# Performance work log

Measured on AMD Instinct MI355X. Metric: run time of the kernel, lower is better.

Reference implementation:

```python
import jax, jax.numpy as jnp
from jax import lax
import numpy as np

D_MODEL = 1024
BATCH = 2
SEQ = 8192
DEPTH = 4

HD = 64
QBLK = 128
A_GROUPS = 3
A_HEADS = 8
A_PATTERNS = ((128, 1), (512, 4), (2048, 16))
A_QKV_W = A_GROUPS * A_HEADS * HD
BRANCH_W = A_HEADS * HD
B_HEADS = 8
B_KV = 2
NSA_CMP_BLK = 32
NSA_CMP_STRIDE = 16
NSA_CMP_HIDDEN = 256
NSA_SEL_BLK = 64
NSA_N_SEL = 16
NSA_WINDOW = 512
C_HEADS = 8
C_KV = 2
C_WINDOW = 128
N_BRANCH = 3
DEEPNORM_ALPHA = (2 * DEPTH) ** 0.25
DEEPNORM_BETA = (8 * DEPTH) ** -0.25
LN_EPS = 1e-5
NEG = -1e30
FORCE_SCORE = 1e4
ATTN_SCALE = HD ** -0.5
IN_WIDTHS = (A_QKV_W, A_QKV_W, A_QKV_W, BRANCH_W,
             B_HEADS * HD, B_KV * HD, B_KV * HD, B_KV * HD, B_KV * HD, B_KV * HD, B_KV * HD,
             BRANCH_W, B_HEADS * 3,
             C_HEADS * HD, C_KV * HD, C_KV * HD, BRANCH_W,
             N_BRANCH * D_MODEL)
IN_COLS = sum(IN_WIDTHS)


def alibi_slopes(n):
    return 2.0 ** (-8.0 * jnp.arange(1, n + 1, dtype=jnp.float32) / n)


def layer_norm(x, g, b):
    xf = x.astype(jnp.float32)
    mu = jnp.mean(xf, axis=-1, keepdims=True)
    var = jnp.mean(jnp.square(xf - mu), axis=-1, keepdims=True)
    return ((xf - mu) * lax.rsqrt(var + LN_EPS) * g.astype(jnp.float32) + b.astype(jnp.float32)).astype(x.dtype)


def banded_attention(q, k, v, slopes, window, dist_scale, sinks=None):
    B, L, H, Dh = q.shape
    Hkv = k.shape[2]
    G = H // Hkv
    nblk = -(-L // QBLK)
    Lp = nblk * QBLK
    nb = -(-window // QBLK)
    pad = Lp - L
    qp = jnp.pad(q, ((0, 0), (0, pad), (0, 0), (0, 0))).reshape(B, nblk, QBLK, Hkv, G, Dh)
    kp = jnp.pad(k, ((0, 0), (nb * QBLK, pad), (0, 0), (0, 0))).reshape(B, nblk + nb, QBLK, Hkv, Dh)
    vp = jnp.pad(v, ((0, 0), (nb * QBLK, pad), (0, 0), (0, 0))).reshape(B, nblk + nb, QBLK, Hkv, Dh)
    kc = jnp.concatenate([kp[:, i:i + nblk] for i in range(nb + 1)], axis=2)
    vc = jnp.concatenate([vp[:, i:i + nblk] for i in range(nb + 1)], axis=2)
    C = (nb + 1) * QBLK
    qi = jnp.arange(QBLK)[:, None]
    ci = jnp.arange(C)[None, :]
    dist = qi - ci + nb * QBLK
    kpos = jnp.arange(nblk)[:, None, None] * QBLK + ci[None] - nb * QBLK
    valid = (dist >= 0)[None] & (dist <= window)[None] & (kpos >= 0)
    s = jnp.einsum('bnikgd,bnckd->bnkgic', qp.astype(jnp.float32), kc.astype(jnp.float32)) * ATTN_SCALE
    s = s - (slopes.reshape(Hkv, G)[:, :, None, None] * dist_scale) * dist.astype(jnp.float32)
    s = jnp.where(valid[None, :, None, None], s, NEG)
    lse = jax.nn.logsumexp(s, axis=-1)
    if sinks is not None:
        lse = jnp.logaddexp(lse, sinks.astype(jnp.float32).reshape(Hkv, G)[:, :, None])
    p = jnp.exp(s - lse[..., None])
    o = jnp.einsum('bnkgic,bnckd->bnikgd', p, vc.astype(jnp.float32))
    o = o.reshape(B, Lp, H, Dh)[:, :L].astype(q.dtype)
    lse = lse.transpose(0, 1, 4, 2, 3).reshape(B, Lp, H)[:, :L]
    return o, lse


def dilated_attention(q, k, v, slopes, window, dilation):
    B, S, H, Dh = q.shape
    r = dilation

    def fold(t):
        return t.reshape(B, S // r, r, t.shape[2], Dh).transpose(0, 2, 1, 3, 4).reshape(B * r, S // r, t.shape[2], Dh)

    o, lse = banded_attention(fold(q), fold(k), fold(v), slopes, window // r, r)
    o = o.reshape(B, r, S // r, H, Dh).transpose(0, 2, 1, 3, 4).reshape(B, S, H, Dh)
    lse = lse.reshape(B, r, S // r, H).transpose(0, 2, 1, 3).reshape(B, S, H)
    return o, lse


def nsa_compress(x, w1, w2, pos):
    B, S, Hkv, Dh = x.shape
    ch = x.reshape(B, S // NSA_CMP_STRIDE, NSA_CMP_STRIDE, Hkv, Dh)
    blocks = jnp.concatenate([ch[:, :-1], ch[:, 1:]], axis=2)
    blocks = blocks + pos[None, None, :, None, :]
    ncmp = blocks.shape[1]
    flat = blocks.transpose(0, 1, 3, 2, 4).reshape(B, ncmp, Hkv, NSA_CMP_BLK * Dh)
    return jax.nn.gelu(flat @ w1) @ w2


def nsa_compressed_and_selected(q, kc, vc, ks, vs, slopes):
    B, S, H, Dh = q.shape
    Hkv = ks.shape[2]
    G = H // Hkv
    ncmp = kc.shape[1]
    nsel = S // NSA_SEL_BLK
    n_pick = min(NSA_N_SEL, nsel)
    nblk = S // QBLK
    cmp_start = jnp.arange(ncmp) * NSA_CMP_STRIDE
    cmp_end = cmp_start + NSA_CMP_BLK - 1
    sel_start = jnp.arange(nsel) * NSA_SEL_BLK
    overlap = ((cmp_start[:, None] < sel_start[None, :] + NSA_SEL_BLK)
               & (cmp_start[:, None] + NSA_CMP_BLK > sel_start[None, :])).astype(jnp.float32)
    slopes_kg = slopes.reshape(Hkv, G)
    kcf = kc.astype(jnp.float32)
    vcf = vc.astype(jnp.float32)
    kT = ks.transpose(0, 2, 1, 3)
    vT = vs.transpose(0, 2, 1, 3)
    bidx = jnp.arange(B)[:, None, None, None]
    hidx = jnp.arange(Hkv)[None, :, None, None]
    jsel = jnp.arange(nsel)[None, :]
    qb = q.reshape(B, nblk, QBLK, Hkv, G, Dh).transpose(1, 0, 2, 3, 4, 5)

    def block(args):
        n, qn = args
        t = n * QBLK + jnp.arange(QBLK)
        qf = qn.astype(jnp.float32)
        s = jnp.einsum('bikgd,bjkd->bkgij', qf, kcf) * ATTN_SCALE
        dist = (t[:, None] - cmp_end[None, :]).astype(jnp.float32)
        valid = dist >= 0
        s = jnp.where(valid, s - slopes_kg[:, :, None, None] * dist, NEG)
        m = jnp.max(s, axis=-1, keepdims=True)
        e = jnp.where(valid, jnp.exp(s - m), 0.0)
        den = jnp.sum(e, axis=-1, keepdims=True)
        p = e / jnp.where(den > 0, den, 1.0)
        o_cmp = jnp.einsum('bkgij,bjkd->bikgd', p, vcf)
        imp = jnp.einsum('bkgij,js->bkis', p, overlap)
        cur = (t // NSA_SEL_BLK)[:, None]
        forced = (jsel == 0) | (jsel == cur) | (jsel == cur - 1)
        allowed = jsel <= cur
        score = jnp.where(forced, FORCE_SCORE, jnp.where(allowed, imp, -1.0))
        _, idx = lax.top_k(score, n_pick)
        pos = (idx[..., None] * NSA_SEL_BLK + jnp.arange(NSA_SEL_BLK)).reshape(B, Hkv, QBLK, n_pick * NSA_SEL_BLK)
        ksel = kT[bidx, hidx, pos].astype(jnp.float32)
        vsel = vT[bidx, hidx, pos].astype(jnp.float32)
        s2 = jnp.einsum('bikgd,bkitd->bkgit', qf, ksel) * ATTN_SCALE
        d2 = (t[None, None, :, None] - pos)[:, :, None]
        s2 = s2 - slopes_kg[None, :, :, None, None] * d2.astype(jnp.float32)
        s2 = jnp.where(d2 >= 0, s2, NEG)
        p2 = jax.nn.softmax(s2, axis=-1)
        o_sel = jnp.einsum('bkgit,bkitd->bikgd', p2, vsel)
        return o_cmp, o_sel

    o_cmp, o_sel = lax.map(block, (jnp.arange(nblk), qb))
    o_cmp = o_cmp.transpose(1, 0, 2, 3, 4, 5).reshape(B, S, H, Dh).astype(q.dtype)
    o_sel = o_sel.transpose(1, 0, 2, 3, 4, 5).reshape(B, S, H, Dh).astype(q.dtype)
    return o_cmp, o_sel


def setup_inputs(seed: int = 0) -> dict:
    key = jax.random.key(seed)
    ks = jax.random.split(key, 11)
    x = jax.random.normal(ks[0], (BATCH, SEQ, D_MODEL), jnp.float32)
    w_in = jax.random.normal(ks[1], (DEPTH, D_MODEL, IN_COLS), jnp.float32) * D_MODEL ** -0.5
    b_in = 0.02 * jax.random.normal(ks[2], (DEPTH, IN_COLS), jnp.float32)
    w_cmp1 = jax.random.normal(ks[3], (DEPTH, 2, NSA_CMP_BLK * HD, NSA_CMP_HIDDEN), jnp.float32) * (NSA_CMP_BLK * HD) ** -0.5
    w_cmp2 = jax.random.normal(ks[4], (DEPTH, 2, NSA_CMP_HIDDEN, HD), jnp.float32) * NSA_CMP_HIDDEN ** -0.5
    cmp_pos = 0.02 * jax.random.normal(ks[5], (DEPTH, 2, NSA_CMP_BLK, HD), jnp.float32)
    sinks = 0.5 * jax.random.normal(ks[6], (DEPTH, C_HEADS), jnp.float32)
    w_branch = jax.random.normal(ks[7], (DEPTH, N_BRANCH, BRANCH_W, D_MODEL), jnp.float32) * (BRANCH_W ** -0.5 * DEEPNORM_BETA)
    w_out = jax.random.normal(ks[8], (DEPTH, D_MODEL, D_MODEL), jnp.float32) * (D_MODEL ** -0.5 * DEEPNORM_BETA)
    ln_g = 1.0 + 0.02 * jax.random.normal(ks[9], (DEPTH, D_MODEL), jnp.float32)
    ln_b = 0.02 * jax.random.normal(ks[10], (DEPTH, D_MODEL), jnp.float32)
    return {"x": x, "w_in": w_in, "b_in": b_in, "w_cmp1": w_cmp1, "w_cmp2": w_cmp2,
            "cmp_pos": cmp_pos, "sinks": sinks, "w_branch": w_branch, "w_out": w_out,
            "ln_g": ln_g, "ln_b": ln_b}


def reference(x, w_in, b_in, w_cmp1, w_cmp2, cmp_pos, sinks, w_branch, w_out, ln_g, ln_b):
    B, S, _ = x.shape
    split_at = np.cumsum(IN_WIDTHS)[:-1].tolist()
    a_slopes = alibi_slopes(A_GROUPS * A_HEADS).reshape(A_GROUPS, A_HEADS)
    b_slopes = alibi_slopes(B_HEADS)
    c_slopes = alibi_slopes(C_HEADS)
    for l in range(DEPTH):
        h = x @ w_in[l] + b_in[l]
        (aq, ak, av, ag, bq, bck, bcv, bsk, bsv, bwk, bwv, bg, bgate,
         cq, ck, cv, cg, mg) = jnp.split(h, split_at, axis=-1)

        aq = aq.reshape(B, S, A_GROUPS, A_HEADS, HD)
        ak = ak.reshape(B, S, A_GROUPS, A_HEADS, HD)
        av = av.reshape(B, S, A_GROUPS, A_HEADS, HD)
        outs, lses = [], []
        for gi, (win, dil) in enumerate(A_PATTERNS):
            o, lse = dilated_attention(aq[:, :, gi], ak[:, :, gi], av[:, :, gi], a_slopes[gi], win, dil)
            outs.append(o)
            lses.append(lse)
        wts = jax.nn.softmax(jnp.stack(lses), axis=0)
        ya = jnp.sum(wts[..., None] * jnp.stack(outs).astype(jnp.float32), axis=0)
        ya = ya.reshape(B, S, BRANCH_W).astype(x.dtype) * jax.nn.silu(ag)

        bq4 = bq.reshape(B, S, B_HEADS, HD)
        kcmp = nsa_compress(bck.reshape(B, S, B_KV, HD), w_cmp1[l, 0], w_cmp2[l, 0], cmp_pos[l, 0])
        vcmp = nsa_compress(bcv.reshape(B, S, B_KV, HD), w_cmp1[l, 1], w_cmp2[l, 1], cmp_pos[l, 1])
        o_cmp, o_sel = nsa_compressed_and_selected(bq4, kcmp, vcmp, bsk.reshape(B, S, B_KV, HD),
                                                   bsv.reshape(B, S, B_KV, HD), b_slopes)
        o_win, _ = banded_attention(bq4, bwk.reshape(B, S, B_KV, HD), bwv.reshape(B, S, B_KV, HD),
                                    b_slopes, NSA_WINDOW - 1, 1)
        gts = jax.nn.sigmoid(bgate.reshape(B, S, B_HEADS, 3))
        yb = gts[..., 0:1] * o_cmp + gts[..., 1:2] * o_sel + gts[..., 2:3] * o_win
        yb = yb.reshape(B, S, BRANCH_W).astype(x.dtype) * jax.nn.silu(bg)

        o_c, _ = banded_attention(cq.reshape(B, S, C_HEADS, HD), ck.reshape(B, S, C_KV, HD),
                                  cv.reshape(B, S, C_KV, HD), c_slopes, C_WINDOW - 1, 1, sinks=sinks[l])
        yc = o_c.reshape(B, S, BRANCH_W).astype(x.dtype) * jax.nn.silu(cg)

        mg = jax.nn.sigmoid(mg.reshape(B, S, N_BRANCH, D_MODEL))
        merged = (mg[:, :, 0] * (ya @ w_branch[l, 0])
                  + mg[:, :, 1] * (yb @ w_branch[l, 1])
                  + mg[:, :, 2] * (yc @ w_branch[l, 2]))
        y = (merged @ w_out[l]).astype(x.dtype)

        x = layer_norm(DEEPNORM_ALPHA * x + y, ln_g[l], ln_b[l])
    return x
```

## Files before the change

### kernel.hip

```cpp
#include <hip/hip_runtime.h>
#include <hip/hip_cooperative_groups.h>
#include <cstdio>
#include <cstdint>
namespace cg = cooperative_groups;

typedef unsigned short u16;
typedef unsigned long long u64;
typedef __attribute__((ext_vector_type(8))) __bf16 bf16x8;
typedef __attribute__((ext_vector_type(2))) __bf16 bf16x2;
typedef __attribute__((ext_vector_type(4))) short s16x4;
typedef __attribute__((ext_vector_type(8))) short s16x8;
typedef __attribute__((ext_vector_type(2))) float f32x2;
typedef __attribute__((ext_vector_type(4))) float f32x4;
typedef __attribute__((ext_vector_type(16))) float f32x16;
typedef __attribute__((ext_vector_type(4))) unsigned u32x4;
typedef __attribute__((ext_vector_type(2))) unsigned u32x2;

constexpr int SEQ = 8192, NTOK = 16384, DM = 1024, DEPTH = 4;
constexpr int HC = 11392;
constexpr int C_AQ = 0, C_AK = 1536, C_AV = 3072, C_AG = 4608, C_BQ = 5120, C_BCK = 5632, C_BCV = 5760,
              C_BSK = 5888, C_BSV = 6016, C_BWK = 6144, C_BWV = 6272, C_BG = 6400, C_CQ = 6912, C_CK = 7424,
              C_CV = 7552, C_CG = 7680, C_MG = 8192, C_BGATE = 11264;
constexpr int IN_COLS = 11288;
constexpr float LOG2E = 1.4426950408889634f;
constexpr float C1 = 0.125f * LOG2E;
constexpr float NEGB = -1e30f;
constexpr float DN_ALPHA = 1.681792830507429f;
constexpr int LDT = 72;
constexpr int SMEM_BYTES = 73728;
constexpr int IMPS = 132;

struct Params {
  const float *x, *w_in, *b_in, *w_cmp1, *w_cmp2, *cmp_pos, *sinks, *w_branch, *w_out, *ln_g, *ln_b;
  float* out;
  u16 *xb, *wt_in, *w1t, *w2t, *wbt, *wot, *h, *oA, *owin, *y, *merged, *kcmp, *vcmp;
  float *bias, *lseA, *z;
  unsigned* ctr;
  unsigned* xbar;
};

__device__ __forceinline__ int tidx() {
  int t = threadIdx.x;
  asm volatile("" : "+v"(t));
  return t;
}
__device__ __forceinline__ float bf2f(u16 v) { return __uint_as_float(((unsigned)v) << 16); }
__device__ __forceinline__ unsigned pack2(float a, float b) {
  f32x2 f = {a, b};
  bf16x2 c = __builtin_convertvector(f, bf16x2);
  return __builtin_bit_cast(unsigned, c);
}
__device__ __forceinline__ u16 f2bf(float a) { return (u16)(pack2(a, 0.f) & 0xffffu); }
__device__ __forceinline__ float lo_f(unsigned v) { return __uint_as_float(v << 16); }
__device__ __forceinline__ float hi_f(unsigned v) { return __uint_as_float(v & 0xffff0000u); }
__device__ __forceinline__ float ex2(float x) { return __builtin_amdgcn_exp2f(x); }
__device__ __forceinline__ float sigmoidf_(float x) { return __builtin_amdgcn_rcpf(1.f + __expf(-x)); }
__device__ __forceinline__ float siluf_(float x) { return x * __builtin_amdgcn_rcpf(1.f + __expf(-x)); }
__device__ __forceinline__ float gelu_tanh(float x) {
  float u = 0.7978845608028654f * (x + 0.044715f * x * x * x);
  float t = 1.f - 2.f / (__expf(2.f * u) + 1.f);
  return 0.5f * x * (1.f + t);
}
__device__ __forceinline__ bf16x8 ld_frag(const u16* p) { return *reinterpret_cast<const bf16x8*>(p); }
__device__ __forceinline__ bf16x8 tr_frag(const u16* p0, const u16* p1) {
  s16x4 lo = __builtin_amdgcn_ds_read_tr16_b64_v4i16((__attribute__((address_space(3))) s16x4*)(p0));
  s16x4 hi = __builtin_amdgcn_ds_read_tr16_b64_v4i16((__attribute__((address_space(3))) s16x4*)(p1));
  s16x8 r = __builtin_shufflevector(lo, hi, 0, 1, 2, 3, 4, 5, 6, 7);
  return __builtin_bit_cast(bf16x8, r);
}
__device__ __forceinline__ f32x4 mfma16(bf16x8 a, bf16x8 b, f32x4 c) {
  return __builtin_amdgcn_mfma_f32_16x16x32_bf16(a, b, c, 0, 0, 0);
}
__device__ __forceinline__ f32x16 mfma32(bf16x8 a, bf16x8 b, f32x16 c) {
  return __builtin_amdgcn_mfma_f32_32x32x16_bf16(a, b, c, 0, 0, 0);
}


__device__ __forceinline__ int next_item(unsigned* ctr, int* slot) {
  __syncthreads();
  if (tidx() == 0) *slot = (int)atomicAdd(ctr, 1u);
  __syncthreads();
  return *slot;
}

__device__ __forceinline__ int src_col_in(int n) {
  return n < 6912 ? n : (n < 11264 ? n + 24 : (n < 11288 ? n - 11264 + 6912 : -1));
}
__device__ __forceinline__ void transpose_tile(const float* __restrict__ src, int Nsrc, u16* __restrict__ dst, int K, int n0, int k0,
                               bool perm, float* tile) {
  const int tx = tidx() & 63, ty = tidx() >> 6;
  const int n = n0 + tx;
// ... 19 lines not shown
    *reinterpret_cast<uint4*>(dst + (size_t)(n0 + nn) * K + k0 + kc * 8) = o;
  }
  __syncthreads();
}

__device__ __forceinline__ void phase_prep(const Params& p, char* smem) {
  float* tile = reinterpret_cast<float*>(smem);
  const int NT_IN = HC / 64;
  const int n_in = DEPTH * NT_IN * 8;
  const int n_c1 = 8 * 4 * 16;
  const int n_c2 = 8 * 1 * 2;
  const int n_br = 12 * 16 * 4;
  const int n_wo = 4 * 16 * 8;
  const int total = n_in + n_c1 + n_c2 + n_br + n_wo;
  for (int idx = blockIdx.x; idx < total; idx += gridDim.x) {
    int i = idx;
    if (i < n_in) {
      int l = i / (NT_IN * 8), r = i % (NT_IN * 8);
      int nt = r / 8, kt = r % 8;
      transpose_tile(p.w_in + (size_t)l * DM * IN_COLS, IN_COLS, p.wt_in + (size_t)l * HC * DM, DM, nt * 64, kt * 128,
                     true, tile);
      continue;
    }
    i -= n_in;
    if (i < n_c1) {
      int mtx = i / 64, r = i % 64;
      int nt = r / 16, kt = r % 16;
      transpose_tile(p.w_cmp1 + (size_t)mtx * 2048 * 256, 256, p.w1t + (size_t)mtx * 256 * 2048, 2048, nt * 64, kt * 128,
                     false, tile);
      continue;
    }
    i -= n_c1;
    if (i < n_c2) {
      int mtx = i / 2, kt = i % 2;
      transpose_tile(p.w_cmp2 + (size_t)mtx * 256 * 64, 64, p.w2t + (size_t)mtx * 64 * 256, 256, 0, kt * 128, false, tile);
      continue;
    }
    i -= n_c2;
    if (i < n_br) {
      int mtx = i / 64, r = i % 64;
      int nt = r / 4, kt = r % 4;
      transpose_tile(p.w_branch + (size_t)mtx * 512 * 1024, 1024, p.wbt + (size_t)mtx * 1024 * 512, 512, nt * 64, kt * 128,
                     false, tile);
      continue;
    }
    i -= n_br;
    {
      int mtx = i / 128, r = i % 128;
      int nt = r / 8, kt = r % 8;
      transpose_tile(p.w_out + (size_t)mtx * 1024 * 1024, 1024, p.wot + (size_t)mtx * 1024 * 1024, 1024, nt * 64, kt * 128,
                     false, tile);
    }
  }
  if (blockIdx.x == 0) p.ctr[tidx()] = 0u;
  const size_t nchunk = (size_t)NTOK * DM / 8;
  for (size_t c = (size_t)blockIdx.x * 256 + tidx(); c < nchunk; c += (size_t)gridDim.x * 256) {
    const float4* s = reinterpret_cast<const float4*>(p.x + c * 8);
    float4 a = s[0], b = s[1];
    uint4 o;
    o.x = pack2(a.x, a.y); o.y = pack2(a.z, a.w); o.z = pack2(b.x, b.y); o.w = pack2(b.z, b.w);
    *reinterpret_cast<uint4*>(p.xb + c * 8) = o;
  }
  for (int c = blockIdx.x * 256 + tidx(); c < DEPTH * HC; c += gridDim.x * 256) {
    int l = c / HC, n = c % HC;
    int sc = src_col_in(n);
    p.bias[c] = sc >= 0 ? p.b_in[(size_t)l * IN_COLS + sc] : 0.f;
  }
}

constexpr int GLD = 64;
constexpr int GSTAGE = 256 * GLD;
template <int NN>
__device__ __forceinline__ void gemm_mainloop(const u16* __restrict__ A, int lda, const u16* __restrict__ B, int ldb,
                                              int K, f32x4 (&acc)[4][NN], u16* smem16) {
  const int tid = tidx(), lane = tid & 63, w = tid >> 6, wm = w >> 1, wn = w & 1;
  const int lr = tid >> 3, lc = (tid & 7) * 8;
  const int wofs = lr * GLD + (((tid & 7) ^ (lr & 7)) * 8);
  const int rph0 = (((lane >> 4) ^ (lane & 7)) * 8);
  u32x4 ra[4], rb[NN];
  const u16* Ap = A + (size_t)lr * lda + lc;
  const u16* Bp = B + (size_t)lr * ldb + lc;
#pragma unroll
  for (int i = 0; i < 4; ++i) ra[i] = *reinterpret_cast<const u32x4*>(Ap + (size_t)(32 * i) * lda);
#pragma unroll
  for (int i = 0; i < NN; ++i) rb[i] = *reinterpret_cast<const u32x4*>(Bp + (size_t)(32 * i) * ldb);
  const int nk = K >> 6;
  {
    u16* sA = smem16;
    u16* sB = smem16 + 128 * GLD;
#pragma unroll
    for (int i = 0; i < 4; ++i) *reinterpret_cast<u32x4*>(sA + 32 * i * GLD + wofs) = ra[i];
#pragma unroll
    for (int i = 0; i < NN; ++i) *reinterpret_cast<u32x4*>(sB + 32 * i * GLD + wofs) = rb[i];
  }
  if (nk > 1) {
#pragma unroll
    for (int i = 0; i < 4; ++i) ra[i] = *reinterpret_cast<const u32x4*>(Ap + (size_t)(32 * i) * lda + 64);
#pragma unroll
    for (int i = 0; i < NN; ++i) rb[i] = *reinterpret_cast<const u32x4*>(Bp + (size_t)(32 * i) * ldb + 64);
  }
  __syncthreads();
  for (int kt = 0; kt < nk; ++kt) {
    const u16* sA = smem16 + (kt & 1) * GSTAGE;
    const u16* sB = sA + 128 * GLD;
#pragma unroll
    for (int kk = 0; kk < 2; ++kk) {
      const int ph = rph0 ^ (kk * 32);
// ... 217 lines not shown
#pragma unroll
          for (int m = 0; m < 4; ++m) {
            const int row = wm * 64 + m * 16 + (lane & 15);
            const uint2 gv = *reinterpret_cast<const uint2*>(s16 + row * LDCW + col);
            acc[m][n][0] *= 1.f + __expf(-lo_f(gv.x));
            acc[m][n][1] *= 1.f + __expf(-hi_f(gv.x));
            acc[m][n][2] *= 1.f + __expf(-lo_f(gv.y));
            acc[m][n][3] *= 1.f + __expf(-hi_f(gv.y));
          }
        }
        __syncthreads();
      }
    }
#pragma unroll
    for (int n = 0; n < 8; ++n) {
      const int col = wn * 128 + n * 16 + (lane >> 4) * 4;
#pragma unroll
      for (int m = 0; m < 4; ++m) {
        const int row = wm * 64 + m * 16 + (lane & 15);
        uint2 pk;
        pk.x = pack2(acc[m][n][0], acc[m][n][1]);
        pk.y = pack2(acc[m][n][2], acc[m][n][3]);
        *reinterpret_cast<uint2*>(s16 + row * LDCW + col) = pk;
      }
    }
    __syncthreads();
#pragma unroll
    for (int i = 0; i < 16; ++i) {
      const int id = tid + 256 * i;
      const int row = id >> 5, ch = id & 31;
      const u32x4 v = *reinterpret_cast<const u32x4*>(s16 + row * LDCW + ch * 8);
      *reinterpret_cast<u32x4*>(p.merged + (size_t)(m0 + row) * DM + n0 + ch * 8) = v;
    }
    __syncthreads();
  }
}

__device__ __forceinline__ void phase_gemm_out(const Params& p, int layer, char* smem) {
  u16* s16 = reinterpret_cast<u16*>(smem);
  const int tid = tidx(), lane = tid & 63, w = tid >> 6, wm = w >> 1, wn = w & 1;
  const float* xres = layer == 0 ? p.x : p.out;
  const int xcd = blockIdx.x & 7, loc = blockIdx.x >> 3, nxl = gridDim.x >> 3;
  const int per_st = (loc < 64 && loc < nxl) ? (64 - loc + nxl - 1) / nxl : 0;
  for (int u = 0; u < per_st; ++u) {
    const int j = loc + u * nxl;
    const int mt = xcd * 16 + (j & 15), nt = j >> 4;
    const int m0 = mt * 128, n0 = nt * 256;
    f32x4 acc[4][8];
#pragma unroll
    for (int m = 0; m < 4; ++m)
#pragma unroll
      for (int n = 0; n < 8; ++n) acc[m][n] = (f32x4){0.f, 0.f, 0.f, 0.f};
    gemm_mainloop_wide(p.merged + (size_t)m0 * DM, DM, p.wot + ((size_t)layer * 1024 + n0) * 1024, 1024, 1024, acc, s16);
    float* sF = reinterpret_cast<float*>(smem);
#pragma unroll 1
    for (int half = 0; half < 2; ++half) {
      if (wm == half) {
#pragma unroll
        for (int n = 0; n < 8; ++n) {
          const int col = wn * 128 + n * 16 + (lane >> 4) * 4;
#pragma unroll
          for (int m = 0; m < 4; ++m) {
            const int row = m * 16 + (lane & 15);
            *reinterpret_cast<f32x4*>(sF + row * 260 + col) = acc[m][n];
          }
        }
      }
      __syncthreads();
#pragma unroll
      for (int i = 0; i < 16; ++i) {
        const int id = tid + 256 * i;
        const int row = id >> 6, c4 = (id & 63) * 4;
        const f32x4 a = *reinterpret_cast<const f32x4*>(sF + row * 260 + c4);
        const size_t g = (size_t)(m0 + half * 64 + row) * DM + n0 + c4;
        const f32x4 xv = *reinterpret_cast<const f32x4*>(xres + g);
        f32x4 o;
        o.x = DN_ALPHA * xv.x + a.x;
        o.y = DN_ALPHA * xv.y + a.y;
        o.z = DN_ALPHA * xv.z + a.z;
        o.w = DN_ALPHA * xv.w + a.w;
        *reinterpret_cast<f32x4*>(p.z + g) = o;
      }
      __syncthreads();
    }
  }
}

__device__ __forceinline__ void phase_ln(const Params& p, int layer) {
  const int lane = tidx() & 63, w = tidx() >> 6;
  const float* g = p.ln_g + (size_t)layer * DM;
  const float* bb = p.ln_b + (size_t)layer * DM;
  for (int idx = blockIdx.x; idx < NTOK / 8; idx += gridDim.x) {
    float4 v[2][4];
#pragma unroll
    for (int r = 0; r < 2; ++r) {
      const float* zr = p.z + (size_t)(idx * 8 + w * 2 + r) * DM;
#pragma unroll
      for (int i = 0; i < 4; ++i) v[r][i] = *reinterpret_cast<const float4*>(zr + lane * 4 + 256 * i);
    }
#pragma unroll
    for (int r = 0; r < 2; ++r) {
      const int row = idx * 8 + w * 2 + r;
      float s = 0.f;
#pragma unroll
      for (int i = 0; i < 4; ++i) s += v[r][i].x + v[r][i].y + v[r][i].z + v[r][i].w;
#pragma unroll
      for (int o = 32; o >= 1; o >>= 1) s += __shfl_xor(s, o);
      const float mu = s * (1.f / DM);
      float q = 0.f;
#pragma unroll
      for (int i = 0; i < 4; ++i) {
        float a = v[r][i].x - mu, b = v[r][i].y - mu, c = v[r][i].z - mu, d = v[r][i].w - mu;
        q += a * a + b * b + c * c + d * d;
      }
#pragma unroll
      for (int o = 32; o >= 1; o >>= 1) q += __shfl_xor(q, o);
      const float rs = rsqrtf(q * (1.f / DM) + 1e-5f);
#pragma unroll
      for (int i = 0; i < 4; ++i) {
        const int c = lane * 4 + 256 * i;
        float4 gg = *reinterpret_cast<const float4*>(g + c);
        float4 be = *reinterpret_cast<const float4*>(bb + c);
        float4 o;
        o.x = (v[r][i].x - mu) * rs * gg.x + be.x;
        o.y = (v[r][i].y - mu) * rs * gg.y + be.y;
        o.z = (v[r][i].z - mu) * rs * gg.z + be.z;
        o.w = (v[r][i].w - mu) * rs * gg.w + be.w;
        *reinterpret_cast<float4*>(p.out + (size_t)row * DM + c) = o;
        if (layer < DEPTH - 1) {
          uint2 ob;
          ob.x = pack2(o.x, o.y); ob.y = pack2(o.z, o.w);
          *reinterpret_cast<uint2*>(p.xb + (size_t)row * DM + c) = ob;
        }
      }
    }
  }
// ... 190 lines not shown
    ldstage(w1, h1, q1, i + 3);
    compute();
    __syncthreads();
  }
  u16* sH = reinterpret_cast<u16*>(smem);
  u16* sW2 = sH + 32 * 264;
#pragma unroll
  for (int m = 0; m < 2; ++m)
#pragma unroll
    for (int n = 0; n < 4; ++n)
#pragma unroll
      for (int e = 0; e < 4; ++e) {
        int row = m * 16 + (lane >> 4) * 4 + e, col = w * 64 + n * 16 + (lane & 15);
        sH[row * 264 + col] = f2bf(gelu_tanh(acc[m][n][e]));
      }
#pragma unroll
  for (int j = 0; j < 8; ++j) {
    int id = tid + 256 * j;
    int row = id >> 5, ch = id & 31;
    uint4 v = *reinterpret_cast<const uint4*>(W2 + (size_t)row * 256 + ch * 8);
    *reinterpret_cast<uint4*>(sW2 + row * 264 + ch * 8) = v;
  }
  __syncthreads();
  f32x4 a2[2];
  a2[0] = (f32x4){0.f, 0.f, 0.f, 0.f};
  a2[1] = (f32x4){0.f, 0.f, 0.f, 0.f};
#pragma unroll
  for (int kk = 0; kk < 8; ++kk) {
    bf16x8 b = ld_frag(sW2 + (w * 16 + (lane & 15)) * 264 + kk * 32 + (lane >> 4) * 8);
#pragma unroll
    for (int m = 0; m < 2; ++m) {
      bf16x8 a = ld_frag(sH + (m * 16 + (lane & 15)) * 264 + kk * 32 + (lane >> 4) * 8);
      a2[m] = mfma16(a, b, a2[m]);
    }
  }
  u16* dst = kvsel ? p.vcmp : p.kcmp;
#pragma unroll
  for (int m = 0; m < 2; ++m)
#pragma unroll
    for (int e = 0; e < 4; ++e) {
      int row = m * 16 + (lane >> 4) * 4 + e, d = w * 16 + (lane & 15);
      int RR = tile * 32 + row;
      if ((RR & 511) < 511) dst[(size_t)RR * 64 + d] = f2bf(a2[m][e]);
    }
  __syncthreads();
}

struct BP {
  const u16 *Q, *K, *V, *gate;
  u16* O;
  float* LSE;
  size_t rs, os, ls;
  int qblk, window, mode, kstart, ntiles, has_sink;
  int gqa, sink_idx;
  float slope_l2;
};
__device__ __forceinline__ void banded_decode(const Params& p, int layer, int i, BP& d) {
  d.gate = nullptr; d.LSE = nullptr; d.rs = HC; d.os = 512; d.ls = 0; d.mode = 0; d.sink_idx = 0; d.has_sink = 0;
  d.gqa = 0;
  float slope;
  if (i < 1024) {
    const int b = i >> 9, kv = (i >> 8) & 1;
    d.qblk = i & 255;
    d.gqa = 1;
    const u16* base = p.h + (size_t)b * SEQ * HC;
    d.Q = base + C_BQ + kv * 256; d.K = base + C_BWK + kv * 64; d.V = base + C_BWV + kv * 64;
    d.window = 511;
    slope = exp2f(-(float)(kv * 4 + 1));
    d.O = p.owin + (size_t)b * SEQ * 512 + kv * 256;
  } else if (i < 4096) {
    i -= 1024;
    const int g = i >> 10, r = i & 1023;
    const int b = r >> 9, hh = (r >> 6) & 7, cb = r & 63;
    const int dil = g == 0 ? 1 : (g == 1 ? 4 : 16);
    const int bpc = 64 / dil;
    const int c = cb / bpc;
    d.qblk = cb % bpc;
    const u16* base = p.h + ((size_t)b * SEQ + c) * HC;
    d.Q = base + C_AQ + g * 512 + hh * 64; d.K = base + C_AK + g * 512 + hh * 64; d.V = base + C_AV + g * 512 + hh * 64;
    d.rs = (size_t)dil * HC;
    d.window = 128;
    slope = exp2f(-8.f * (float)(g * 8 + hh + 1) / 24.f) * (float)dil;
    d.O = p.oA + ((size_t)g * NTOK + (size_t)b * SEQ + c) * 512 + hh * 64;
    d.os = (size_t)dil * 512;
    d.LSE = p.lseA + ((size_t)g * NTOK + (size_t)b * SEQ + c) * 8 + hh;
    d.ls = (size_t)dil * 8;
  } else {
    i -= 4096;
    const int b = i >> 9, kv = (i >> 8) & 1;
    d.qblk = i & 255;
    d.gqa = 1;
    const u16* base = p.h + (size_t)b * SEQ * HC;
    d.Q = base + C_CQ + kv * 256; d.K = base + C_CK + kv * 64; d.V = base + C_CV + kv * 64;
    d.window = 127;
    slope = exp2f(-(float)(kv * 4 + 1));
    d.has_sink = 1;
    d.sink_idx = layer * 8 + kv * 4;
    d.mode = 1;
    d.O = p.y + ((size_t)2 * NTOK + (size_t)b * SEQ) * 512 + kv * 256;
    d.gate = base + C_CG + kv * 256;
  }
  d.slope_l2 = slope * LOG2E;
  if (d.gqa) {
    const int q0 = d.qblk * 32, lo = q0 - d.window;
    const int ks = lo > 0 ? (lo & ~63) : 0;
    int nt = (((q0 + 32 + 63) & ~63) - ks) >> 6;
    if (nt < 2) nt = 2;
    d.kstart = ks;
    d.ntiles = nt;
  } else {
    const int nb = (d.window + 127) >> 7;
    int ks = d.qblk * 128 - nb * 128;
    if (ks < 0) ks = 0;
    d.kstart = ks;
    d.ntiles = (d.qblk * 128 + 128 - ks) >> 6;
  }
}

__device__ __forceinline__ void phase_attn1(const Params& p, int layer, char* smem) {
  int* slot = reinterpret_cast<int*>(smem + SMEM_BYTES);
  unsigned* ctrA = p.ctr + layer * 4;
  unsigned* ctrB = ctrA + 1;
  for (;;) {
    const int i = next_item(ctrA, slot);
    if (i >= 256) break;
    if (i < 128) compress_item(p, layer, i >> 6, i & 63, smem);
    else gemm_in_tail_item(p, layer, i - 128, smem);
  }
  const int NBI = 5120;
  u16* sbase = reinterpret_cast<u16*>(smem);
  int gt = 0;
  const int tid = tidx(), lane = tid & 63, w = tid >> 6, hs = lane >> 5;
  int cur = next_item(ctrB, slot);
  int nxt = NBI;
  if (cur < NBI) nxt = next_item(ctrB, slot);
  BP bp;
  u32x4 ka[2], va[2], kb2[2], vb2[2];
  bf16x8 qf[4], qfn[4];
  f32x16 o[2];
  float m = 0.f, l = 0.f;
  int ti = 0;
  if (cur < NBI) {
    banded_decode(p, layer, cur, bp);
    tile_ld<false>(ka, bp.K + (size_t)bp.kstart * bp.rs, bp.rs, 64, tid);
    tile_ld<false>(va, bp.V + (size_t)bp.kstart * bp.rs, bp.rs, 64, tid);
    const int qp0 = (bp.gqa ? bp.qblk * 32 : bp.qblk * 128 + w * 32) + (lane & 31);
    const int hq0 = bp.gqa ? w * 64 : 0;
#pragma unroll
    for (int ks = 0; ks < 4; ++ks) qfn[ks] = ld_frag(bp.Q + hq0 + (size_t)qp0 * bp.rs + ks * 16 + hs * 8);
    asm volatile("" ::: "memory");
    tile_ld<false>(kb2, bp.K + (size_t)(bp.kstart + 64) * bp.rs, bp.rs, 64, tid);
    tile_ld<false>(vb2, bp.V + (size_t)(bp.kstart + 64) * bp.rs, bp.rs, 64, tid);
  }
  auto step = [&](u32x4 (&kr)[2], u32x4 (&vr)[2]) {
    const int qw0 = bp.gqa ? bp.qblk * 32 : bp.qblk * 128 + w * 32;
    const int qpos = qw0 + (lane & 31);
    const int hof = bp.gqa ? w * 64 : 0;
    const float slope_w = bp.gqa ? bp.slope_l2 * (1.f / (float)(1 << w)) : bp.slope_l2;
    if (ti == 0) {
#pragma unroll
      for (int ks = 0; ks < 4; ++ks) qf[ks] = qfn[ks];
#pragma unroll
      for (int i = 0; i < 16; ++i) { o[0][i] = 0.f; o[1][i] = 0.f; }
      m = 0.f; l = 0.f;
    }
    u16* sK = sbase + (gt & 1) * (128 * LDT);
    u16* sV = sK + 64 * LDT;
    tile_st(sK, kr, tid);
    tile_st(sV, vr, tid);
    __syncthreads();
    if (ti == 0 && tid == 0) *slot = (int)atomicAdd(ctrB, 1u);
    const int kt0 = bp.kstart + ti * 64;
    {
      const int t2 = ti + 2;
      if (t2 < bp.ntiles) {
        tile_ld<false>(kr, bp.K + (size_t)(bp.kstart + t2 * 64) * bp.rs, bp.rs, 64, tid);
        tile_ld<false>(vr, bp.V + (size_t)(bp.kstart + t2 * 64) * bp.rs, bp.rs, 64, tid);
      } else if (nxt < NBI) {
        BP bn;
        banded_decode(p, layer, nxt, bn);
        const int tn = t2 - bp.ntiles;
        tile_ld<false>(kr, bn.K + (size_t)(bn.kstart + tn * 64) * bn.rs, bn.rs, 64, tid);
        tile_ld<false>(vr, bn.V + (size_t)(bn.kstart + tn * 64) * bn.rs, bn.rs, 64, tid);
        if (tn == 0) {
          const int qpn = (bn.gqa ? bn.qblk * 32 : bn.qblk * 128 + w * 32) + (lane & 31);
          const int hqn = bn.gqa ? w * 64 : 0;
#pragma unroll
          for (int ks = 0; ks < 4; ++ks) qfn[ks] = ld_frag(bn.Q + hqn + (size_t)qpn * bn.rs + ks * 16 + hs * 8);
        }
      }
    }
    if (kt0 <= qw0 + 31 && kt0 + 63 >= qw0 - bp.window) {
      f32x16 st[2];
      qk_tile(sK, qf, st, lane);
      add_bias(st, slope_w, slope_w * (float)(kt0 + 4 * hs - qpos) - m);
      {
        const int d0 = qpos - kt0 - 4 * hs;
        if (kt0 + 63 > qw0) {
#pragma unroll
          for (int kb = 0; kb < 2; ++kb)
#pragma unroll
            for (int r = 0; r < 16; ++r)
              st[kb][r] = (kb * 32 + (r & 3) + 8 * (r >> 2) <= d0) ? st[kb][r] : NEGB;
        }
        if (kt0 < qw0 + 31 - bp.window) {
          const int dlo = d0 - bp.window;
#pragma unroll
          for (int kb = 0; kb < 2; ++kb)
#pragma unroll
            for (int r = 0; r < 16; ++r)
              st[kb][r] = (kb * 32 + (r & 3) + 8 * (r >> 2) >= dlo) ? st[kb][r] : NEGB;
        }
      }
      const float alpha = softmax_step(st, m, l);
      if (__any(alpha != 1.f)) {
#pragma unroll
        for (int i = 0; i < 16; ++i) { o[0][i] *= alpha; o[1][i] *= alpha; }
      }
      pv_tile(sV, st, o, lane);
    }
    ++gt;
    if (ti + 1 < bp.ntiles) {
      ++ti;
    } else {
      float lt = l + __shfl_xor(l, 32);
      if (bp.has_sink) lt += ex2(p.sinks[bp.sink_idx + w] * LOG2E - m);
      const float inv = 1.f / lt;
      if (bp.LSE != nullptr && hs == 0) bp.LSE[(size_t)qpos * bp.ls] = m + __log2f(lt);
      u16* sO = sbase + 2 * (128 * LDT) + w * (32 * LDT);
#pragma unroll
      for (int db = 0; db < 2; ++db)
#pragma unroll
        for (int q4 = 0; q4 < 4; ++q4) {
          const int d0 = db * 32 + 8 * q4 + 4 * hs;
          float v0 = o[db][4 * q4 + 0] * inv, v1 = o[db][4 * q4 + 1] * inv, v2 = o[db][4 * q4 + 2] * inv,
                v3 = o[db][4 * q4 + 3] * inv;
          if (bp.mode == 1) {
            uint2 gv = *reinterpret_cast<const uint2*>(bp.gate + hof + (size_t)qpos * bp.rs + d0);
            v0 *= siluf_(lo_f(gv.x)); v1 *= siluf_(hi_f(gv.x)); v2 *= siluf_(lo_f(gv.y)); v3 *= siluf_(hi_f(gv.y));
          }
          uint2 ov;
          ov.x = pack2(v0, v1); ov.y = pack2(v2, v3);
          *reinterpret_cast<uint2*>(sO + (lane & 31) * LDT + d0) = ov;
        }
      asm volatile("s_waitcnt lgkmcnt(0)" ::: "memory");
#pragma unroll
      for (int i = 0; i < 4; ++i) {
        const int row = (lane >> 3) + 8 * i, ch = lane & 7;
        const u32x4 v = *reinterpret_cast<const u32x4*>(sO + row * LDT + ch * 8);
        *reinterpret_cast<u32x4*>(bp.O + hof + (size_t)(qw0 + row) * bp.os + ch * 8) = v;
      }
      const int nn = *slot;
      cur = nxt;
      nxt = nn;
      ti = 0;
      if (cur < NBI) banded_decode(p, layer, cur, bp);
    }
  };
  while (cur < NBI) {
    step(ka, va);
    if (cur >= NBI) break;
    step(kb2, vb2);
  }
  __syncthreads();
}

__device__ __forceinline__ void nsa_item(const Params& p, int b, int kv, int chunk, char* smem) {
  u16* sbase = reinterpret_cast<u16*>(smem);
  int gt = 0;
  float* impAll = reinterpret_cast<float*>(smem + 36864);
  u64* selmask = reinterpret_cast<u64*>(smem + 36864 + 16896);
  u64* unionm = selmask + 64;
  const int tid = tidx(), lane = tid & 63, w = tid >> 6;
  const int hs = lane >> 5, n = lane & 31, g = n & 3, qi = n >> 2;
  const int head = kv * 4 + g;
  const int t0 = chunk * 32;
  const int t = t0 + 8 * w + qi;
  const int cur = t0 >> 6;
  const float slope_l2 = exp2f(-(float)(head + 1)) * LOG2E;
  float* impw = impAll + w * 8 * IMPS;
  unsigned* keyw = reinterpret_cast<unsigned*>(impw);
  const u16* hrow = p.h + ((size_t)b * SEQ + t) * HC;
  bf16x8 qf[4];
#pragma unroll
  for (int ks = 0; ks < 4; ++ks) qf[ks] = ld_frag(hrow + C_BQ + head * 64 + ks * 16 + hs * 8);
  for (int i = lane; i < 8 * IMPS; i += 64) impw[i] = 0.f;

  const u16* kc = p.kcmp + (size_t)(b * 2 + kv) * 512 * 64;
  const u16* vc = p.vcmp + (size_t)(b * 2 + kv) * 512 * 64;
  const int ncmp = 2 * chunk + 1;
  const int ntile = (ncmp + 63) >> 6;
  const int jmax = (t - 31) >> 4;
  const int jmax_w = (t0 + 8 * w - 31) >> 4;
  const float sl16 = 16.f * slope_l2;
  const float cb = slope_l2 * (float)(31 - t);
  u32x4 kr[2], vr[2];
  float m = 0.f, l = 0.f;
  tile_ld(kr, kc, 64, 511, tid);
  for (int tl = 0; tl < ntile; ++tl, ++gt) {
    const int j0 = tl * 64;
    u16* sK = sbase + (gt & 1) * (128 * LDT);
    tile_st(sK, kr, tid);
    __syncthreads();
// ... 263 lines not shown
#pragma unroll
        for (unsigned j = 0; j < 16; ++j) {
          const unsigned c = xb_ld(&bar[XB_XCNT(j)]);
          sum += c;
          cnt += (c > 0u) ? 1u : 0u;
          mine = (j == x) ? c : mine;
        }
        nloc = mine > 0u ? mine : 1u;
        nx = cnt > 0u ? cnt : 1u;
        if (sum == G) break;
        __builtin_amdgcn_s_sleep(1);
        if ((++sp & 255u) == 0u) {
          if (xb_ld(&bar[XB_TMO])) break;
          if (sp > XB_SPIN_CAP) { atomicAdd(&bar[XB_TMO], 1u); break; }
        }
      }
      xst[0] = nloc;
      xst[1] = nx;
    }
    const unsigned old = xb_add(&bar[XB_XSUB(x)], 1u);
    const unsigned gen = old / nloc;
    if (old + 1u == (gen + 1u) * nloc) {
      __builtin_amdgcn_fence(__ATOMIC_RELEASE, "agent");
      asm volatile("s_waitcnt vmcnt(0)" ::: "memory");
      const unsigned og = xb_add(&bar[XB_TOP], 1u);
      const unsigned tg = og / nx;
      if (og + 1u == (tg + 1u) * nx) xb_add(&bar[XB_TOPGEN], 1u);
      else XB_SPIN(xb_ld(&bar[XB_TOPGEN]) == tg, bar);
      __builtin_amdgcn_fence(__ATOMIC_ACQUIRE, "agent");
      xb_add(&bar[XB_XGEN(x)], 1u);
      asm volatile("s_waitcnt vmcnt(0)" ::: "memory");
    } else {
      XB_SPIN(xb_ld(&bar[XB_XGEN(x)]) == gen, bar);
      __builtin_amdgcn_fence(__ATOMIC_ACQUIRE, "agent");
      asm volatile("s_waitcnt vmcnt(0)" ::: "memory");
    }
  }
  __syncthreads();
}

__global__ void __launch_bounds__(256, 2) mega(Params p, int ph_lo, int ph_hi) {
  __shared__ __attribute__((aligned(16))) char smem[SMEM_BYTES + 16];
  __shared__ unsigned xst[4];
  cg::grid_group grid = cg::this_grid();
  if (ph_hi < 0) grid.sync();
  if (threadIdx.x == 0) {
    const unsigned x = xb_xcc_id();
    xst[0] = 0u;
    xst[1] = 0u;
    xst[2] = x;
    (void)xb_add(&p.xbar[XB_XCNT(x)], 1u);
  }
  for (int ph = ph_lo; ph <= ph_hi; ++ph) {
    if (ph > ph_lo) xcd_barrier(p.xbar, xst);
    if (ph == 0) {
      phase_prep(p, smem);
    } else {
      const int layer = (ph - 1) / 6, s = (ph - 1) % 6;
      switch (s) {
        case 0: phase_gemm_in(p, layer, smem); break;
        case 1: phase_attn1(p, layer, smem); break;
        case 2: phase_attn2(p, layer, smem); break;
        case 3: phase_gemm_branch(p, layer, smem); break;
        case 4: phase_gemm_out(p, layer, smem); break;
        default: phase_ln(p, layer); break;
      }
    }
  }
}

extern "C" void kernel_launch(void* const* d_in, const int* in_sizes, int n_in, void* d_out, int out_size, void* d_ws,
                              size_t ws_size, hipStream_t stream) {
  Params p{};
  p.x = (const float*)d_in[0];
  p.w_in = (const float*)d_in[1];
  p.b_in = (const float*)d_in[2];
  p.w_cmp1 = (const float*)d_in[3];
  p.w_cmp2 = (const float*)d_in[4];
  p.cmp_pos = (const float*)d_in[5];
  p.sinks = (const float*)d_in[6];
  p.w_branch = (const float*)d_in[7];
  p.w_out = (const float*)d_in[8];
  p.ln_g = (const float*)d_in[9];
  p.ln_b = (const float*)d_in[10];
  p.out = (float*)d_out;
  char* ws = (char*)d_ws;
  size_t off = 0;
  auto take = [&](size_t bytes) { char* r = ws + off; off += (bytes + 255) & ~(size_t)255; return r; };
  p.xb = (u16*)take((size_t)NTOK * DM * 2);
  p.wt_in = (u16*)take((size_t)DEPTH * HC * DM * 2);
  p.w1t = (u16*)take((size_t)DEPTH * 2 * 256 * 2048 * 2);
  p.w2t = (u16*)take((size_t)DEPTH * 2 * 64 * 256 * 2);
  p.wbt = (u16*)take((size_t)DEPTH * 3 * 1024 * 512 * 2);
  p.wot = (u16*)take((size_t)DEPTH * 1024 * 1024 * 2);
  p.bias = (float*)take((size_t)DEPTH * HC * 4);
  p.h = (u16*)take((size_t)NTOK * HC * 2);
  p.z = (float*)p.h;
  p.oA = (u16*)take((size_t)3 * NTOK * 512 * 2);
  p.merged = p.oA;
  p.lseA = (float*)take((size_t)3 * NTOK * 8 * 4);
  p.owin = (u16*)take((size_t)NTOK * 512 * 2);
  p.y = (u16*)take((size_t)3 * NTOK * 512 * 2);
  p.kcmp = (u16*)take((size_t)4 * 512 * 64 * 2);
  p.vcmp = (u16*)take((size_t)4 * 512 * 64 * 2);
  p.ctr = (unsigned*)take(1024);
  p.xbar = (unsigned*)take(16384);

  static int grid_blocks = 0;
  if (!grid_blocks) {
    int dev = 0, cus = 0, per_cu = 0;
    hipGetDevice(&dev);
    hipDeviceGetAttribute(&cus, hipDeviceAttributeMultiprocessorCount, dev);
    hipOccupancyMaxActiveBlocksPerMultiprocessor(&per_cu, mega, 256, 0);
    if (per_cu < 1) per_cu = 1;
    if (per_cu > 2) per_cu = 2;
    grid_blocks = cus * per_cu;
  }
  hipMemsetAsync(p.xbar, 0, 16384, stream);
  int lo = 0, hi = 6 * DEPTH;
  void* args[] = {&p, &lo, &hi};
  hipError_t e = hipLaunchCooperativeKernel((void*)mega, dim3(grid_blocks), dim3(256), args, 0, stream);
  if (e != hipSuccess) fprintf(stderr, "cooperative launch failed: %s (grid %d)\n", hipGetErrorString(e), grid_blocks);
}
```

Before: 4.156 ms.

## Fuse DeepNorm LayerNorm into output GEMM epilogue and drop GQA banded path

When the grid has 512 blocks, the output-projection GEMM epilogue keeps the residual sum in shared memory and computes per-row partial sums and sums of squares. It exchanges them across the four column-tile blocks of each row tile through global partial buffers and a spin counter, then applies LayerNorm and writes out and xb directly, so the separate LN phase and one grid barrier are skipped. This removes a full write and re-read of z. It also adds an inter-block spin wait, which can deadlock if those blocks are not co-resident, and the variance now comes from E[x²]−μ² rather than two passes. Separately, the NSA window and gpt-oss banded items now run one query head per 128-row block instead of the grouped-head 32-row GQA layout, and the sink logit is precomputed when the item is decoded.

```diff
diff --git a/kernel.hip b/kernel.hip
--- a/kernel.hip
+++ b/kernel.hip
@@ -37,6 +37,7 @@
   float *bias, *lseA, *z;
   unsigned* ctr;
   unsigned* xbar;
+  unsigned* lnpart;
 };
 
 __device__ __forceinline__ int tidx() {
@@ -162,7 +163,10 @@
                      false, tile);
     }
   }
-  if (blockIdx.x == 0) p.ctr[tidx()] = 0u;
+  if (blockIdx.x == 0) {
+#pragma unroll
+    for (int q = 0; q < 5; ++q) p.ctr[q * 256 + tidx()] = 0u;
+  }
   const size_t nchunk = (size_t)NTOK * DM / 8;
   for (size_t c = (size_t)blockIdx.x * 256 + tidx(); c < nchunk; c += (size_t)gridDim.x * 256) {
     const float4* s = reinterpret_cast<const float4*>(p.x + c * 8);
@@ -486,7 +490,13 @@
 #pragma unroll
       for (int n = 0; n < 8; ++n) acc[m][n] = (f32x4){0.f, 0.f, 0.f, 0.f};
     gemm_mainloop_wide(p.merged + (size_t)m0 * DM, DM, p.wot + ((size_t)layer * 1024 + n0) * 1024, 1024, 1024, acc, s16);
+    const bool fused = (gridDim.x == 512);
     float* sF = reinterpret_cast<float*>(smem);
+    float* sStat = reinterpret_cast<float*>(smem + 66560);
+    float* sQ = reinterpret_cast<float*>(smem + 67584);
+    unsigned* part = p.lnpart + ((size_t)(layer * 128 + mt) * 4) * 256;
+    const float* gam = p.ln_g + (size_t)layer * DM + n0;
+    const float* bet = p.ln_b + (size_t)layer * DM + n0;
 #pragma unroll 1
     for (int half = 0; half < 2; ++half) {
       if (wm == half) {
@@ -513,9 +523,80 @@
         o.y = DN_ALPHA * xv.y + a.y;
         o.z = DN_ALPHA * xv.z + a.z;
         o.w = DN_ALPHA * xv.w + a.w;
-        *reinterpret_cast<f32x4*>(p.z + g) = o;
+        if (fused) *reinterpret_cast<f32x4*>(sF + row * 260 + c4) = o;
+        else *reinterpret_cast<f32x4*>(p.z + g) = o;
       }
       __syncthreads();
+      if (fused) {
+        {
+          const int r = tid & 63, qd = tid >> 6;
+          float s1 = 0.f, s2 = 0.f;
+#pragma unroll 4
+          for (int k = 0; k < 16; ++k) {
+            const f32x4 v = *reinterpret_cast<const f32x4*>(sF + r * 260 + qd * 64 + k * 4);
+            s1 += v.x + v.y + v.z + v.w;
+            s2 += v.x * v.x + v.y * v.y + v.z * v.z + v.w * v.w;
+          }
+          sQ[(qd * 64 + r) * 2] = s1;
+          sQ[(qd * 64 + r) * 2 + 1] = s2;
+        }
+        __syncthreads();
+        unsigned* cnt = p.ctr + 256 + ((layer * 128 + mt) * 2 + half);
+        if (tid < 64) {
+          const float s1 = sQ[tid * 2] + sQ[(64 + tid) * 2] + sQ[(128 + tid) * 2] + sQ[(192 + tid) * 2];
+          const float s2 = sQ[tid * 2 + 1] + sQ[(64 + tid) * 2 + 1] + sQ[(128 + tid) * 2 + 1] + sQ[(192 + tid) * 2 + 1];
+          unsigned* dst = part + nt * 256 + (half * 64 + tid) * 2;
+          __hip_atomic_store(dst, __float_as_uint(s1), __ATOMIC_RELAXED, __HIP_MEMORY_SCOPE_AGENT);
+          __hip_atomic_store(dst + 1, __float_as_uint(s2), __ATOMIC_RELAXED, __HIP_MEMORY_SCOPE_AGENT);
+        }
+        asm volatile("s_waitcnt vmcnt(0)" ::: "memory");
+        __syncthreads();
+        if (tid == 0) {
+          __hip_atomic_fetch_add(cnt, 1u, __ATOMIC_RELAXED, __HIP_MEMORY_SCOPE_AGENT);
+          unsigned sp = 0u;
+          while (__hip_atomic_load(cnt, __ATOMIC_RELAXED, __HIP_MEMORY_SCOPE_AGENT) < 4u) {
+            __builtin_amdgcn_s_sleep(1);
+            if (++sp > (1u << 22)) break;
+          }
+        }
+        __syncthreads();
+        if (tid < 64) {
+          float s1 = 0.f, s2 = 0.f;
+#pragma unroll
+          for (int q = 0; q < 4; ++q) {
+            const unsigned* sp_ = part + q * 256 + (half * 64 + tid) * 2;
+            s1 += __uint_as_float(__hip_atomic_load(const_cast<unsigned*>(sp_), __ATOMIC_RELAXED, __HIP_MEMORY_SCOPE_AGENT));
+            s2 += __uint_as_float(__hip_atomic_load(const_cast<unsigned*>(sp_) + 1, __ATOMIC_RELAXED, __HIP_MEMORY_SCOPE_AGENT));
+          }
+          const float mu = s1 * (1.f / DM);
+          const float var = fmaxf(s2 * (1.f / DM) - mu * mu, 0.f);
+          sStat[tid * 2] = mu;
+          sStat[tid * 2 + 1] = rsqrtf(var + 1e-5f);
+        }
+        __syncthreads();
+#pragma unroll 4
+        for (int i = 0; i < 16; ++i) {
+          const int id = tid + 256 * i;
+          const int row = id >> 6, c4 = (id & 63) * 4;
+          const size_t g = (size_t)(m0 + half * 64 + row) * DM + n0 + c4;
+          const f32x4 zv = *reinterpret_cast<const f32x4*>(sF + row * 260 + c4);
+          const f32x4 gg = *reinterpret_cast<const f32x4*>(gam + c4);
+          const f32x4 be = *reinterpret_cast<const f32x4*>(bet + c4);
+          const float mu = sStat[row * 2], rs = sStat[row * 2 + 1];
+          f32x4 o;
+          o.x = (zv.x - mu) * rs * gg.x + be.x;
+          o.y = (zv.y - mu) * rs * gg.y + be.y;
+          o.z = (zv.z - mu) * rs * gg.z + be.z;
+          o.w = (zv.w - mu) * rs * gg.w + be.w;
+          *reinterpret_cast<f32x4*>(p.out + g) = o;
+          if (layer < DEPTH - 1) {
+            uint2 ob;
+            ob.x = pack2(o.x, o.y); ob.y = pack2(o.z, o.w);
+            *reinterpret_cast<uint2*>(p.xb + g) = ob;
+          }
+        }
+        __syncthreads();
+      }
     }
   }
 }
@@ -812,22 +893,19 @@
   float* LSE;
   size_t rs, os, ls;
   int qblk, window, mode, kstart, ntiles, has_sink;
-  int gqa, sink_idx;
-  float slope_l2;
+  float slope_l2, sink_l2;
 };
 __device__ __forceinline__ void banded_decode(const Params& p, int layer, int i, BP& d) {
-  d.gate = nullptr; d.LSE = nullptr; d.rs = HC; d.os = 512; d.ls = 0; d.mode = 0; d.sink_idx = 0; d.has_sink = 0;
-  d.gqa = 0;
+  d.gate = nullptr; d.LSE = nullptr; d.rs = HC; d.os = 512; d.ls = 0; d.mode = 0; d.sink_l2 = 0.f; d.has_sink = 0;
   float slope;
   if (i < 1024) {
-    const int b = i >> 9, kv = (i >> 8) & 1;
-    d.qblk = i & 255;
-    d.gqa = 1;
+    const int b = i >> 9, hh = (i >> 6) & 7;
+    d.qblk = i & 63;
     const u16* base = p.h + (size_t)b * SEQ * HC;
-    d.Q = base + C_BQ + kv * 256; d.K = base + C_BWK + kv * 64; d.V = base + C_BWV + kv * 64;
+    d.Q = base + C_BQ + hh * 64; d.K = base + C_BWK + (hh >> 2) * 64; d.V = base + C_BWV + (hh >> 2) * 64;
     d.window = 511;
-    slope = exp2f(-(float)(kv * 4 + 1));
-    d.O = p.owin + (size_t)b * SEQ * 512 + kv * 256;
+    slope = exp2f(-(float)(hh + 1));
+    d.O = p.owin + (size_t)b * SEQ * 512 + hh * 64;
   } else if (i < 4096) {
     i -= 1024;
     const int g = i >> 10, r = i & 1023;
@@ -847,34 +925,24 @@
     d.ls = (size_t)dil * 8;
   } else {
     i -= 4096;
-    const int b = i >> 9, kv = (i >> 8) & 1;
-    d.qblk = i & 255;
-    d.gqa = 1;
+    const int b = i >> 9, hh = (i >> 6) & 7;
+    d.qblk = i & 63;
     const u16* base = p.h + (size_t)b * SEQ * HC;
-    d.Q = base + C_CQ + kv * 256; d.K = base + C_CK + kv * 64; d.V = base + C_CV + kv * 64;
+    d.Q = base + C_CQ + hh * 64; d.K = base + C_CK + (hh >> 2) * 64; d.V = base + C_CV + (hh >> 2) * 64;
     d.window = 127;
-    slope = exp2f(-(float)(kv * 4 + 1));
+    slope = exp2f(-(float)(hh + 1));
     d.has_sink = 1;
-    d.sink_idx = layer * 8 + kv * 4;
+    d.sink_l2 = p.sinks[layer * 8 + hh] * LOG2E;
     d.mode = 1;
-    d.O = p.y + ((size_t)2 * NTOK + (size_t)b * SEQ) * 512 + kv * 256;
-    d.gate = base + C_CG + kv * 256;
+    d.O = p.y + ((size_t)2 * NTOK + (size_t)b * SEQ) * 512 + hh * 64;
+    d.gate = base + C_CG + hh * 64;
   }
   d.slope_l2 = slope * LOG2E;
-  if (d.gqa) {
-    const int q0 = d.qblk * 32, lo = q0 - d.window;
-    const int ks = lo > 0 ? (lo & ~63) : 0;
-    int nt = (((q0 + 32 + 63) & ~63) - ks) >> 6;
-    if (nt < 2) nt = 2;
-    d.kstart = ks;
-    d.ntiles = nt;
-  } else {
-    const int nb = (d.window + 127) >> 7;
-    int ks = d.qblk * 128 - nb * 128;
-    if (ks < 0) ks = 0;
-    d.kstart = ks;
-    d.ntiles = (d.qblk * 128 + 128 - ks) >> 6;
-  }
+  const int nb = (d.window + 127) >> 7;
+  int ks = d.qblk * 128 - nb * 128;
+  if (ks < 0) ks = 0;
+  d.kstart = ks;
+  d.ntiles = (d.qblk * 128 + 128 - ks) >> 6;
 }
 
 __device__ __forceinline__ void phase_attn1(const Params& p, int layer, char* smem) {
@@ -904,19 +972,16 @@
     banded_decode(p, layer, cur, bp);
     tile_ld<false>(ka, bp.K + (size_t)bp.kstart * bp.rs, bp.rs, 64, tid);
     tile_ld<false>(va, bp.V + (size_t)bp.kstart * bp.rs, bp.rs, 64, tid);
-    const int qp0 = (bp.gqa ? bp.qblk * 32 : bp.qblk * 128 + w * 32) + (lane & 31);
-    const int hq0 = bp.gqa ? w * 64 : 0;
-#pragma unroll
-    for (int ks = 0; ks < 4; ++ks) qfn[ks] = ld_frag(bp.Q + hq0 + (size_t)qp0 * bp.rs + ks * 16 + hs * 8);
+    const int qp0 = bp.qblk * 128 + w * 32 + (lane & 31);
+#pragma unroll
+    for (int ks = 0; ks < 4; ++ks) qfn[ks] = ld_frag(bp.Q + (size_t)qp0 * bp.rs + ks * 16 + hs * 8);
     asm volatile("" ::: "memory");
     tile_ld<false>(kb2, bp.K + (size_t)(bp.kstart + 64) * bp.rs, bp.rs, 64, tid);
     tile_ld<false>(vb2, bp.V + (size_t)(bp.kstart + 64) * bp.rs, bp.rs, 64, tid);
   }
   auto step = [&](u32x4 (&kr)[2], u32x4 (&vr)[2]) {
-    const int qw0 = bp.gqa ? bp.qblk * 32 : bp.qblk * 128 + w * 32;
+    const int qw0 = bp.qblk * 128 + w * 32;
     const int qpos = qw0 + (lane & 31);
-    const int hof = bp.gqa ? w * 64 : 0;
-    const float slope_w = bp.gqa ? bp.slope_l2 * (1.f / (float)(1 << w)) : bp.slope_l2;
     if (ti == 0) {
 #pragma unroll
       for (int ks = 0; ks < 4; ++ks) qf[ks] = qfn[ks];
@@ -943,17 +1008,16 @@
         tile_ld<false>(kr, bn.K + (size_t)(bn.kstart + tn * 64) * bn.rs, bn.rs, 64, tid);
         tile_ld<false>(vr, bn.V + (size_t)(bn.kstart + tn * 64) * bn.rs, bn.rs, 64, tid);
         if (tn == 0) {
-          const int qpn = (bn.gqa ? bn.qblk * 32 : bn.qblk * 128 + w * 32) + (lane & 31);
-          const int hqn = bn.gqa ? w * 64 : 0;
-#pragma unroll
-          for (int ks = 0; ks < 4; ++ks) qfn[ks] = ld_frag(bn.Q + hqn + (size_t)qpn * bn.rs + ks * 16 + hs * 8);
+          const int qpn = bn.qblk * 128 + w * 32 + (lane & 31);
+#pragma unroll
+          for (int ks = 0; ks < 4; ++ks) qfn[ks] = ld_frag(bn.Q + (size_t)qpn * bn.rs + ks * 16 + hs * 8);
         }
       }
     }
     if (kt0 <= qw0 + 31 && kt0 + 63 >= qw0 - bp.window) {
       f32x16 st[2];
       qk_tile(sK, qf, st, lane);
-      add_bias(st, slope_w, slope_w * (float)(kt0 + 4 * hs - qpos) - m);
+      add_bias(st, bp.slope_l2, bp.slope_l2 * (float)(kt0 + 4 * hs - qpos) - m);
       {
         const int d0 = qpos - kt0 - 4 * hs;
         if (kt0 + 63 > qw0) {
@@ -984,7 +1048,7 @@
       ++ti;
     } else {
       float lt = l + __shfl_xor(l, 32);
-      if (bp.has_sink) lt += ex2(p.sinks[bp.sink_idx + w] * LOG2E - m);
+      if (bp.has_sink) lt += ex2(bp.sink_l2 - m);
       const float inv = 1.f / lt;
       if (bp.LSE != nullptr && hs == 0) bp.LSE[(size_t)qpos * bp.ls] = m + __log2f(lt);
       u16* sO = sbase + 2 * (128 * LDT) + w * (32 * LDT);
@@ -996,7 +1060,7 @@
           float v0 = o[db][4 * q4 + 0] * inv, v1 = o[db][4 * q4 + 1] * inv, v2 = o[db][4 * q4 + 2] * inv,
                 v3 = o[db][4 * q4 + 3] * inv;
           if (bp.mode == 1) {
-            uint2 gv = *reinterpret_cast<const uint2*>(bp.gate + hof + (size_t)qpos * bp.rs + d0);
+            uint2 gv = *reinterpret_cast<const uint2*>(bp.gate + (size_t)qpos * bp.rs + d0);
             v0 *= siluf_(lo_f(gv.x)); v1 *= siluf_(hi_f(gv.x)); v2 *= siluf_(lo_f(gv.y)); v3 *= siluf_(hi_f(gv.y));
           }
           uint2 ov;
@@ -1008,7 +1072,7 @@
       for (int i = 0; i < 4; ++i) {
         const int row = (lane >> 3) + 8 * i, ch = lane & 7;
         const u32x4 v = *reinterpret_cast<const u32x4*>(sO + row * LDT + ch * 8);
-        *reinterpret_cast<u32x4*>(bp.O + hof + (size_t)(qw0 + row) * bp.os + ch * 8) = v;
+        *reinterpret_cast<u32x4*>(bp.O + (size_t)(qw0 + row) * bp.os + ch * 8) = v;
       }
       const int nn = *slot;
       cur = nxt;
@@ -1378,6 +1442,8 @@
     (void)xb_add(&p.xbar[XB_XCNT(x)], 1u);
   }
   for (int ph = ph_lo; ph <= ph_hi; ++ph) {
+    const bool ln_fused = (gridDim.x == 512) && ph > 0 && ((ph - 1) % 6 == 5);
+    if (ln_fused) continue;
     if (ph > ph_lo) xcd_barrier(p.xbar, xst);
     if (ph == 0) {
       phase_prep(p, smem);
@@ -1429,7 +1495,8 @@
   p.y = (u16*)take((size_t)3 * NTOK * 512 * 2);
   p.kcmp = (u16*)take((size_t)4 * 512 * 64 * 2);
   p.vcmp = (u16*)take((size_t)4 * 512 * 64 * 2);
-  p.ctr = (unsigned*)take(1024);
+  p.ctr = (unsigned*)take(8192);
+  p.lnpart = (unsigned*)take((size_t)DEPTH * 128 * 4 * 128 * 2 * 4);
   p.xbar = (unsigned*)take(16384);
 
   static int grid_blocks = 0;
```

Result: no change. 4.091 ms (-1.6%).
